# Optimization experiments

Hardware: AMD Instinct MI355X
Metric: run time of the kernel (lower is better)

## Reference

```python
import math
import jax
import jax.numpy as jnp
from jax import lax
import numpy as np

D_MODEL = 1024
BATCH = 4
SEQ = 4096
DEPTH = 2
DEC_BATCH = 128
DEC_SEQ = 1
PAST_LEN = 8192

GDN_HEADS = 4
GDN_DK = 128
GDN_DV = 128
GDN_CHUNK = 64
CONV_W = 4
LRU_WIDTH = 512
LRU_BLOCKS = 8
LRU_BW = LRU_WIDTH // LRU_BLOCKS
LRU_C = 8.0
SWA_HEADS = 16
SWA_KV_HEADS = 4
SWA_HEAD_DIM = 64
SWA_GROUP = SWA_HEADS // SWA_KV_HEADS
WINDOW = 128
REL_BUCKETS = 32
REL_MAX_DIST = 128
PEER_HEADS = 8
PEER_N_KEYS = 128
PEER_N_EXPERTS = PEER_N_KEYS ** 2
PEER_D_QUERY = 256
PEER_D_SUB = PEER_D_QUERY // 2
PEER_TOPK = 16
PEER_BLOCK = 128
DN_ALPHA = (2 * DEPTH) ** 0.25
DN_BETA = (8 * DEPTH) ** -0.25
LN_EPS = 1e-5
N_AB = (DEPTH + 1) // 2
N_C = DEPTH // 2
GDN_QK_W = GDN_HEADS * GDN_DK
GDN_V_W = GDN_HEADS * GDN_DV
GDN_CONV_CH = 2 * GDN_QK_W + GDN_V_W
AB_IN_COLS = GDN_CONV_CH + GDN_V_W + 2 * GDN_HEADS + 2 * LRU_WIDTH
AB_MIX_W = GDN_V_W + LRU_WIDTH
SWA_Q_W = SWA_HEADS * SWA_HEAD_DIM
SWA_KV_W = SWA_KV_HEADS * SWA_HEAD_DIM
C_IN_COLS = SWA_Q_W + 2 * SWA_KV_W


F32 = jnp.float32


def layer_norm(x, g, b):
    xf = x.astype(F32)
    mu = xf.mean(-1, keepdims=True)
    var = jnp.square(xf - mu).mean(-1, keepdims=True)
    return ((xf - mu) * lax.rsqrt(var + LN_EPS) * g + b).astype(x.dtype)


def causal_conv(x, w, buf, bias=None):
    xp = jnp.concatenate([buf.astype(x.dtype), x], axis=1)
    t_len = x.shape[1]
    y = sum(xp[:, i:i + t_len] * w[i] for i in range(CONV_W))
    if bias is not None:
        y = y + bias
    return y, xp[:, -(CONV_W - 1):]


def l2_normalize(x):
    return x * lax.rsqrt(jnp.sum(x * x, axis=-1, keepdims=True) + 1e-6)


def gated_delta_rule(q, k, v, g, beta, s0):
    bsz, t_len, n_h, _ = q.shape
    n_chunks = -(-t_len // GDN_CHUNK)
    pad = n_chunks * GDN_CHUNK - t_len

    def chunks(t):
        t = jnp.pad(t, [(0, 0), (0, pad)] + [(0, 0)] * (t.ndim - 2))
        t = t.reshape((bsz, n_chunks, GDN_CHUNK) + t.shape[2:])
        return jnp.moveaxis(t, 3, 1)

    q, k, v, g, beta = (chunks(t) for t in (q, k, v, g, beta))
    idx = jnp.arange(GDN_CHUNK)
    incl = idx[:, None] >= idx[None, :]
    strict = idx[:, None] > idx[None, :]
    gc = jnp.cumsum(g, axis=-1)
    decay = jnp.exp(jnp.where(incl, gc[..., :, None] - gc[..., None, :], -jnp.inf))
    kb = k * beta[..., None]
    lower = jnp.where(strict, jnp.einsum('bhncd,bhnsd->bhncs', kb, k) * decay, 0.0)
    rhs = jnp.concatenate([v * beta[..., None], kb * jnp.exp(gc)[..., None]], axis=-1)
    sol = lax.linalg.triangular_solve(lower, rhs, left_side=True, lower=True, unit_diagonal=True)
    u, w = sol[..., :GDN_DV], sol[..., GDN_DV:]
    qk = jnp.einsum('bhncd,bhnsd->bhncs', q, k) * decay

    def step(s, inp):
        q_c, k_c, u_c, w_c, gc_c, qk_c = inp
        v_new = u_c - jnp.einsum('bhcd,bhde->bhce', w_c, s)
        o = (jnp.einsum('bhcd,bhde->bhce', q_c * jnp.exp(gc_c)[..., None], s)
             + jnp.einsum('bhcs,bhse->bhce', qk_c, v_new))
        g_last = gc_c[..., -1:]
        s = (s * jnp.exp(g_last)[..., None]
             + jnp.einsum('bhcd,bhce->bhde', k_c * jnp.exp(g_last - gc_c)[..., None], v_new))
        return s, o

    xs = tuple(jnp.moveaxis(t, 2, 0) for t in (q, k, u, w, gc, qk))
    s_last, o = lax.scan(step, s0, xs)
    o = jnp.moveaxis(o, 0, 2).reshape(bsz, n_h, n_chunks * GDN_CHUNK, GDN_DV)[:, :, :t_len]
    return jnp.moveaxis(o, 1, 2), s_last


def _lru_combine(e1, e2):
    return e1[0] * e2[0], e2[0] * e1[1] + e2[1]


def rg_lru(x, h0, w_r, b_r, w_i, b_i, lam):
    bsz, t_len, _ = x.shape
    xf = x.astype(F32)
    xb = xf.reshape(bsz, t_len, LRU_BLOCKS, LRU_BW)
    r = jax.nn.sigmoid(jnp.einsum('btnc,ncd->btnd', xb, w_r).reshape(bsz, t_len, LRU_WIDTH) + b_r)
    i = jax.nn.sigmoid(jnp.einsum('btnc,ncd->btnd', xb, w_i).reshape(bsz, t_len, LRU_WIDTH) + b_i)
    log_a = -LRU_C * r * jax.nn.softplus(-lam.astype(F32))
    a = jnp.exp(log_a)
    b = jnp.sqrt(-jnp.expm1(2.0 * log_a)) * (i * xf)
    b = b.at[:, 0].add(a[:, 0] * h0.astype(F32))
    _, h = lax.associative_scan(_lru_combine, (a, b), axis=1)
    return h, h[:, -1]


def ab_mixer(x, s0, gdn_buf, h0, lru_buf, w_in, gdn_conv_w, gdn_a_log, gdn_dt_bias, gdn_norm_w,
             lru_conv_w, lru_conv_b, lru_w_r, lru_b_r, lru_w_i, lru_b_i, lru_lam, w_out):
    bsz, t_len, _ = x.shape
    proj = x @ w_in
    splits = np.cumsum([GDN_CONV_CH, GDN_V_W, GDN_HEADS, GDN_HEADS, LRU_WIDTH]).tolist()
    qkv, z, a_raw, b_raw, xr, gate = jnp.split(proj, splits, axis=-1)
    qkv, gdn_buf_new = causal_conv(qkv, gdn_conv_w, gdn_buf)
    qkv = jax.nn.silu(qkv).astype(F32)
    q, k, v = jnp.split(qkv, [GDN_QK_W, 2 * GDN_QK_W], axis=-1)
    q = l2_normalize(q.reshape(bsz, t_len, GDN_HEADS, GDN_DK)) * (GDN_DK ** -0.5)
    k = l2_normalize(k.reshape(bsz, t_len, GDN_HEADS, GDN_DK))
    v = v.reshape(bsz, t_len, GDN_HEADS, GDN_DV)
    beta = jax.nn.sigmoid(b_raw.astype(F32))
    g = -jnp.exp(gdn_a_log.astype(F32)) * jax.nn.softplus(a_raw.astype(F32) + gdn_dt_bias)
    o, s_new = gated_delta_rule(q, k, v, g, beta, s0.astype(F32))
    o = o * lax.rsqrt(jnp.mean(o * o, axis=-1, keepdims=True) + 1e-6) * gdn_norm_w
    o = o * jax.nn.silu(z.astype(F32).reshape(bsz, t_len, GDN_HEADS, GDN_DV))
    o_a = o.reshape(bsz, t_len, GDN_V_W).astype(x.dtype)
    xr, lru_buf_new = causal_conv(xr, lru_conv_w, lru_buf, lru_conv_b)
    h, h_last = rg_lru(xr, h0, lru_w_r, lru_b_r, lru_w_i, lru_b_i, lru_lam)
    o_b = (jax.nn.gelu(gate.astype(F32)) * h).astype(x.dtype)
    y = jnp.concatenate([o_a, o_b], axis=-1) @ w_out
    return y, s_new, gdn_buf_new, h_last, lru_buf_new


def t5_bucket(rel):
    n = jnp.maximum(rel, 0)
    exact = REL_BUCKETS // 2
    nf = jnp.maximum(n, 1).astype(F32)
    large = exact + (jnp.log(nf / exact) / math.log(REL_MAX_DIST / exact)
                     * (REL_BUCKETS - exact)).astype(jnp.int32)
    return jnp.where(n < exact, n, jnp.minimum(large, REL_BUCKETS - 1))


def swa_project(x, w_in, b_in):
    bsz, t_len, _ = x.shape
    proj = x @ w_in + b_in
    q, k, v = jnp.split(proj, [SWA_Q_W, SWA_Q_W + SWA_KV_W], axis=-1)
    return (q.reshape(bsz, t_len, SWA_KV_HEADS, SWA_GROUP, SWA_HEAD_DIM),
            k.reshape(bsz, t_len, SWA_KV_HEADS, SWA_HEAD_DIM),
            v.reshape(bsz, t_len, SWA_KV_HEADS, SWA_HEAD_DIM))


def banded_attention(q, k, v, qpos, kpos, rel_bias, sinks):
    n_blk, n_q = qpos.shape
    n_k = kpos.shape[1]
    rel = qpos[:, :, None] - kpos[:, None, :]
    mask = (rel >= 0) & (rel < WINDOW) & (kpos[:, None, :] >= 0)
    bias = rel_bias.astype(F32)[t5_bucket(rel)]
    bias = bias.reshape(n_blk, n_q, n_k, SWA_KV_HEADS, SWA_GROUP).transpose(0, 3, 4, 1, 2)
    logits = (jnp.einsum('bnqhgd,bnkhd->bnhgqk', q.astype(F32), k.astype(F32)) * (SWA_HEAD_DIM ** -0.5)
              + bias[None])
    logits = jnp.where(mask[None, :, None, None], logits, -jnp.inf)
    sink = sinks.astype(F32).reshape(SWA_KV_HEADS, SWA_GROUP)[None, None, :, :, None, None]
    m = jnp.maximum(logits.max(-1, keepdims=True), sink)
    p = jnp.exp(logits - m)
    probs = p / (p.sum(-1, keepdims=True) + jnp.exp(sink - m))
    return jnp.einsum('bnhgqk,bnkhd->bnqhgd', probs, v.astype(F32))


def swa_prompt(x, w_in, b_in, sinks, w_out, b_out, rel_bias):
    bsz, t_len, _ = x.shape
    q, k, v = swa_project(x, w_in, b_in)
    n_blk = t_len // WINDOW

    def key_blocks(t):
        tp = jnp.concatenate([jnp.zeros_like(t[:, :WINDOW]), t], axis=1)
        prev = tp[:, :t_len].reshape((bsz, n_blk, WINDOW) + t.shape[2:])
        cur = tp[:, WINDOW:].reshape((bsz, n_blk, WINDOW) + t.shape[2:])
        return jnp.concatenate([prev, cur], axis=2)

    base = jnp.arange(n_blk)[:, None] * WINDOW
    qpos = base + jnp.arange(WINDOW)[None, :]
    kpos = base - WINDOW + jnp.arange(2 * WINDOW)[None, :]
    qb = q.reshape(bsz, n_blk, WINDOW, SWA_KV_HEADS, SWA_GROUP, SWA_HEAD_DIM)
    o = banded_attention(qb, key_blocks(k), key_blocks(v), qpos, kpos, rel_bias, sinks)
    y = o.reshape(bsz, t_len, SWA_Q_W).astype(x.dtype) @ w_out + b_out
    return y, k[:, -WINDOW:], v[:, -WINDOW:]


def swa_sample(x, k_buf, v_buf, w_in, b_in, sinks, w_out, b_out, rel_bias):
    bsz, t_len, _ = x.shape
    q, k, v = swa_project(x, w_in, b_in)
    wb = k_buf.shape[1]
    kc = jnp.concatenate([k_buf.astype(k.dtype), k], axis=1)
    vc = jnp.concatenate([v_buf.astype(v.dtype), v], axis=1)
    qpos = (PAST_LEN + jnp.arange(t_len))[None, :]
    kpos = (PAST_LEN - wb + jnp.arange(wb + t_len))[None, :]
    o = banded_attention(q[:, None], kc[:, None], vc[:, None], qpos, kpos, rel_bias, sinks)[:, 0]
    y = o.reshape(bsz, t_len, SWA_Q_W).astype(x.dtype) @ w_out + b_out
    return y, kc[:, -wb:], vc[:, -wb:]


def peer(x, w_q, sub_keys, u_tab, v_tab):
    shp = x.shape
    t = x.reshape(-1, D_MODEL)
    n_tok = t.shape[0]
    n_blocks = -(-n_tok // PEER_BLOCK)
    t = jnp.pad(t, ((0, n_blocks * PEER_BLOCK - n_tok), (0, 0)))
# ... rest of the reference not shown
```

## Files before the change

### kernel.hip

```cpp
#include <hip/hip_runtime.h>
#include <hip/hip_cooperative_groups.h>
#include <cstdio>
#include <cstdint>
namespace cg = cooperative_groups;

namespace pg8 {
#define PG8_LAS __attribute__((address_space(3)))
typedef unsigned short bf16_t;
typedef short bf16x8 __attribute__((ext_vector_type(8)));
typedef float f32x4 __attribute__((ext_vector_type(4)));
typedef unsigned u32x4 __attribute__((ext_vector_type(4)));
constexpr int BM = 256, BK = 64, HALF = 128, HTB = HALF * BK * 2  , STAGE_BYTES = 8 * HTB, NXCD = 8, WGM = 8;

__host__ __device__ __forceinline__ int lds_byte(int r, int c) { const int st = (r >> 4) * 2 + (c >> 5), rr = r & 15, cc = c & 31, ob = rr * 64 + cc * 2; return st * 1024 + (ob ^ (((ob >> 9) & 1) << 5)); }
__host__ __device__ __forceinline__ void stage_rc(int b, int& R, int& C) { const int st = b / 1024, sb = b % 1024, swz = sb ^ (((sb >> 9) & 1) << 5); R = (st >> 1) * 16 + swz / 64; C = (st & 1) * 32 + (swz % 64) / 2; }
__host__ __device__ __forceinline__ int perm32(int rho) { const int n = rho >> 4, i = rho & 15; return 8 * (i >> 2) + 4 * n + (i & 3); }

struct Unit { int pm, pn; };
struct Gemm { const bf16_t* A; const bf16_t* Bt; int M, N, K; };

struct StaticOrder {
    int nM, nN, nwg, G, c;
    __host__ __device__ void init(int M, int N, int G_, int c_) { nM = M / BM; nN = N / BM; nwg = nM * nN; G = G_; c = c_; }
    __host__ __device__ bool next(int i, Unit& u) const {
// ... 673 lines not shown
    const float rs = rsqrtf(wave_sum(q) * (1.0f / 1024.0f) + LN_EPS);
    float o[16];
#pragma unroll
    for (int j = 0; j < 4; ++j) {
        const f32x4 g4 = *(const f32x4*)(g + lane * 16 + j * 4), b4 = *(const f32x4*)(bta + lane * 16 + j * 4);
        o[j * 4 + 0] = v[j * 4 + 0] * rs * g4.x + b4.x; o[j * 4 + 1] = v[j * 4 + 1] * rs * g4.y + b4.y; o[j * 4 + 2] = v[j * 4 + 2] * rs * g4.z + b4.z; o[j * 4 + 3] = v[j * 4 + 3] * rs * g4.w + b4.w;
        *(f32x4*)(orow + lane * 16 + j * 4) = (f32x4){o[j * 4 + 0], o[j * 4 + 1], o[j * 4 + 2], o[j * 4 + 3]};
    }
    if (obrow) {
        v4u w0, w1; w0.x = pk2(o[0], o[1]); w0.y = pk2(o[2], o[3]); w0.z = pk2(o[4], o[5]); w0.w = pk2(o[6], o[7]); w1.x = pk2(o[8], o[9]); w1.y = pk2(o[10], o[11]); w1.z = pk2(o[12], o[13]); w1.w = pk2(o[14], o[15]);
        *(v4u*)(obrow + lane * 16) = w0; *(v4u*)(obrow + lane * 16 + 8) = w1;
    }
}


__device__ __forceinline__ void peer_expert_blk(const float* __restrict__ xrow, const int* __restrict__ exr, const float* __restrict__ gar,
                                                const unsigned char* __restrict__ U, const unsigned char* __restrict__ V, const float* __restrict__ SU, const float* __restrict__ SV,
                                                const float* __restrict__ g, const float* __restrict__ bta, float* __restrict__ orow, bf16* __restrict__ obrow, int lane, int wave, float* smem) {
    const bool hi32 = (lane & 32) != 0, hi16 = (lane & 16) != 0;
    const __amdgpu_buffer_rsrc_t ursrc = __builtin_amdgcn_make_buffer_rsrc((void*)U, 0, 16384 * 1024, 0x00020000);
    const __amdgpu_buffer_rsrc_t vrsrc = __builtin_amdgcn_make_buffer_rsrc((void*)V, 0, 16384 * 1024, 0x00020000);
    const int voff = lane * 16;
    float xv[16];
#pragma unroll
    for (int j = 0; j < 4; ++j) { const f32x4 t = *(const f32x4*)(xrow + lane * 16 + j * 4); xv[j * 4 + 0] = t.x; xv[j * 4 + 1] = t.y; xv[j * 4 + 2] = t.z; xv[j * 4 + 3] = t.w; }
    const int id0 = exr[lane], id1 = exr[64 + lane];
    const float su0 = SU[id0], su1 = SU[id1];
    const float gs0 = gar[lane] * SV[id0], gs1 = gar[64 + lane] * SV[id1];
    float acc[16];
#pragma unroll
    for (int i = 0; i < 16; ++i) acc[i] = 0.f;
    v4u ua[4], va[4], ub[4], vb[4];
    const int g0 = wave * 4;
    PE_LOAD(ua, va, g0); PE_LOAD(ub, vb, g0 + 1);
    PE_COMP(ua, va, g0); PE_LOAD(ua, va, g0 + 2);
    PE_COMP(ub, vb, g0 + 1); PE_LOAD(ub, vb, g0 + 3);
    PE_COMP(ua, va, g0 + 2);
    PE_COMP(ub, vb, g0 + 3);
    float* accs = smem;
    float* sred = smem + 8192;
#pragma unroll
    for (int j = 0; j < 4; ++j) *(f32x4*)(accs + wave * 1024 + lane * 16 + j * 4) = (f32x4){acc[j * 4 + 0], acc[j * 4 + 1], acc[j * 4 + 2], acc[j * 4 + 3]};
    __syncthreads();
    const int tid = wave * 64 + lane;
    float v0 = ALPHA * xrow[tid * 2], v1 = ALPHA * xrow[tid * 2 + 1];
#pragma unroll
    for (int w = 0; w < 8; ++w) { v0 += accs[w * 1024 + tid * 2]; v1 += accs[w * 1024 + tid * 2 + 1]; }
    const float s = wave_sum(v0 + v1);
    if (lane == 0) sred[wave] = s;
    __syncthreads();
    float mean = 0.f;
#pragma unroll
    for (int w = 0; w < 8; ++w) mean += sred[w];
    mean *= (1.0f / 1024.0f);
    __syncthreads();
    const float d0 = v0 - mean, d1 = v1 - mean;
    const float q = wave_sum(d0 * d0 + d1 * d1);
    if (lane == 0) sred[wave] = q;
    __syncthreads();
    float var = 0.f;
#pragma unroll
    for (int w = 0; w < 8; ++w) var += sred[w];
    const float rs = rsqrtf(var * (1.0f / 1024.0f) + LN_EPS);
    const float o0 = d0 * rs * g[tid * 2] + bta[tid * 2], o1 = d1 * rs * g[tid * 2 + 1] + bta[tid * 2 + 1];
    *(float2*)(orow + tid * 2) = make_float2(o0, o1);
    if (obrow) *(unsigned*)(obrow + tid * 2) = pk2(o0, o1);
    __syncthreads();
}

__device__ __forceinline__ void row_to_fp8_sliced(const float* __restrict__ xrow, unsigned char* __restrict__ tab, int r, float* __restrict__ scale, int lane) {
    f32x4 v[4]; float am = 0.f;
#pragma unroll
    for (int j = 0; j < 4; ++j) { v[j] = *(const f32x4*)(xrow + lane * 16 + j * 4); am = fmaxf(am, fmaxf(fmaxf(fabsf(v[j].x), fabsf(v[j].y)), fmaxf(fabsf(v[j].z), fabsf(v[j].w)))); }
    am = wave_max(am);
    const float s = am > 0.f ? am * (1.0f / 448.0f) : 1.0f, inv = 1.0f / s;
    v4u o; unsigned w;
    w = 0u; w = __builtin_amdgcn_cvt_pk_fp8_f32(v[0].x * inv, v[0].y * inv, w, false); w = __builtin_amdgcn_cvt_pk_fp8_f32(v[0].z * inv, v[0].w * inv, w, true); o.x = w;
    w = 0u; w = __builtin_amdgcn_cvt_pk_fp8_f32(v[1].x * inv, v[1].y * inv, w, false); w = __builtin_amdgcn_cvt_pk_fp8_f32(v[1].z * inv, v[1].w * inv, w, true); o.y = w;
    w = 0u; w = __builtin_amdgcn_cvt_pk_fp8_f32(v[2].x * inv, v[2].y * inv, w, false); w = __builtin_amdgcn_cvt_pk_fp8_f32(v[2].z * inv, v[2].w * inv, w, true); o.z = w;
    w = 0u; w = __builtin_amdgcn_cvt_pk_fp8_f32(v[3].x * inv, v[3].y * inv, w, false); w = __builtin_amdgcn_cvt_pk_fp8_f32(v[3].z * inv, v[3].w * inv, w, true); o.w = w;
    *(v4u*)(tab + ((size_t)(lane >> 3) * 16384 + r) * 128 + (lane & 7) * 16) = o;
    if (lane == 0) *scale = s;
}
__device__ __forceinline__ void peer_u_pass(const bf16* __restrict__ xrow, const int* __restrict__ exr, const unsigned char* __restrict__ U8x, float* __restrict__ pd, int x, int lane) {
    const int e8 = lane >> 3, c = lane & 7;
    f32x2_t xp[8];
#pragma unroll
    for (int j = 0; j < 2; ++j) { const v4u t = *(const v4u*)(xrow + x * 128 + c * 16 + j * 8);
        xp[j * 4 + 0] = (f32x2_t){bflo(t.x), bfhi(t.x)}; xp[j * 4 + 1] = (f32x2_t){bflo(t.y), bfhi(t.y)}; xp[j * 4 + 2] = (f32x2_t){bflo(t.z), bfhi(t.z)}; xp[j * 4 + 3] = (f32x2_t){bflo(t.w), bfhi(t.w)}; }
    const __amdgpu_buffer_rsrc_t ursrc = __builtin_amdgcn_make_buffer_rsrc((void*)U8x, 0, 16384 * 128, 0x00020000);
    v4u wa[8], wb[8];
    float d[16];
    int ids[16];
#pragma unroll
    for (int j = 0; j < 4; ++j) { const v4u t = *(const v4u*)(exr + e8 * 16 + j * 4); ids[j * 4 + 0] = (int)t.x; ids[j * 4 + 1] = (int)t.y; ids[j * 4 + 2] = (int)t.z; ids[j * 4 + 3] = (int)t.w; }
#pragma unroll
    for (int g = 0; g < 8; ++g) wa[g] = __builtin_amdgcn_raw_buffer_load_b128(ursrc, ids[g] * 128 + c * 16, 0, 0);
#pragma unroll
    for (int g = 0; g < 8; ++g) wb[g] = __builtin_amdgcn_raw_buffer_load_b128(ursrc, ids[8 + g] * 128 + c * 16, 0, 0);
#define PU_DOT1(w_, k_) do { a_ = __builtin_elementwise_fma(__builtin_amdgcn_cvt_pk_f32_fp8((w_), false), xp[(k_) * 2], a_); a_ = __builtin_elementwise_fma(__builtin_amdgcn_cvt_pk_f32_fp8((w_), true), xp[(k_) * 2 + 1], a_); } while (0)
#pragma unroll
    for (int g = 0; g < 8; ++g) { f32x2_t a_ = (f32x2_t){0.f, 0.f}; PU_DOT1(wa[g].x, 0); PU_DOT1(wa[g].y, 1); PU_DOT1(wa[g].z, 2); PU_DOT1(wa[g].w, 3); d[g] = a_.x + a_.y; }
#pragma unroll
    for (int g = 0; g < 8; ++g) { f32x2_t a_ = (f32x2_t){0.f, 0.f}; PU_DOT1(wb[g].x, 0); PU_DOT1(wb[g].y, 1); PU_DOT1(wb[g].z, 2); PU_DOT1(wb[g].w, 3); d[8 + g] = a_.x + a_.y; }
#pragma unroll
    for (int g = 0; g < 16; ++g) { d[g] += DPPF(d[g], 0xB1, 0xf); d[g] += DPPF(d[g], 0x4E, 0xf); d[g] += DPPF(d[g], 0x141, 0xf); }
    if (c == 0) {
#pragma unroll
        for (int j = 0; j < 4; ++j) *(f32x4*)(pd + e8 * 16 + j * 4) = (f32x4){d[j * 4 + 0], d[j * 4 + 1], d[j * 4 + 2], d[j * 4 + 3]};
    }
}
#define PV_LOAD(VB, grp) do { _Pragma("unroll") for (int i_ = 0; i_ < 4; ++i_) { const int e_ = (grp) * 4 + i_; \
        const int id_ = __builtin_amdgcn_readlane(e_ < 64 ? id0 : id1, e_ & 63); \
        VB[i_] = __builtin_amdgcn_raw_buffer_load_b128(vrsrc, voff, (unsigned)id_ * 1024u, 0); } } while (0)
#define PV_COMP(VB, grp) do { _Pragma("unroll") for (int i_ = 0; i_ < 4; ++i_) { const int e_ = (grp) * 4 + i_; \
        const float cf_ = __uint_as_float(__builtin_amdgcn_readlane(__float_as_uint(e_ < 64 ? cf0 : cf1), e_ & 63)); \
        PE_AXPY4(VB[i_].x, 0); PE_AXPY4(VB[i_].y, 1); PE_AXPY4(VB[i_].z, 2); PE_AXPY4(VB[i_].w, 3); } } while (0)
#define PV_COEFS() \
    const int id0 = exr[lane], id1 = exr[64 + lane]; \
    float dot0 = 0.f, dot1 = 0.f; \
    { const int p0 = lane, p1 = 64 + lane;        \
      _Pragma("unroll") for (int x_ = 0; x_ < 8; ++x_) { dot0 += pdt[(size_t)x_ * NT * 128 + p0]; dot1 += pdt[(size_t)x_ * NT * 128 + p1]; } } \
    const float cf0 = gar[lane] * SV[id0] * geluf_(SU[id0] * dot0), cf1 = gar[64 + lane] * SV[id1] * geluf_(SU[id1] * dot1);
__device__ __forceinline__ void peer_v_w(const float* __restrict__ xrow, const int* __restrict__ exr, const float* __restrict__ gar, const float* __restrict__ pdt,
                                         const unsigned char* __restrict__ V, const float* __restrict__ SU, const float* __restrict__ SV,
                                         const float* __restrict__ g, const float* __restrict__ bta, float* __restrict__ orow, bf16* __restrict__ obrow, int lane) {
    const __amdgpu_buffer_rsrc_t vrsrc = __builtin_amdgcn_make_buffer_rsrc((void*)V, 0, 16384 * 1024, 0x00020000);
    const int voff = lane * 16;
    PV_COEFS()
    float acc[16];
#pragma unroll
    for (int i = 0; i < 16; ++i) acc[i] = 0.f;
    v4u va[4], vb[4], vc[4];
    PV_LOAD(va, 0); PV_LOAD(vb, 1);
#pragma unroll 1
    for (int grp = 0; grp < 30; grp += 3) {
        PV_LOAD(vc, grp + 2);
        PV_COMP(va, grp);
        PV_LOAD(va, grp + 3);
        PV_COMP(vb, grp + 1);
        PV_LOAD(vb, grp + 4);
        PV_COMP(vc, grp + 2);
    }
    PV_COMP(va, 30); PV_COMP(vb, 31);
    float xv[16];
#pragma unroll
    for (int j = 0; j < 4; ++j) { const f32x4 t = *(const f32x4*)(xrow + lane * 16 + j * 4); xv[j * 4 + 0] = t.x; xv[j * 4 + 1] = t.y; xv[j * 4 + 2] = t.z; xv[j * 4 + 3] = t.w; }
    float v[16]; float s = 0.f;
#pragma unroll
    for (int i = 0; i < 16; ++i) { v[i] = ALPHA * xv[i] + acc[i]; s += v[i]; }
    const float mean = wave_sum(s) * (1.0f / 1024.0f); float q = 0.f;
#pragma unroll
    for (int i = 0; i < 16; ++i) { v[i] -= mean; q += v[i] * v[i]; }
    const float rs = rsqrtf(wave_sum(q) * (1.0f / 1024.0f) + LN_EPS);
    float o[16];
#pragma unroll
    for (int j = 0; j < 4; ++j) {
        const f32x4 g4 = *(const f32x4*)(g + lane * 16 + j * 4), b4 = *(const f32x4*)(bta + lane * 16 + j * 4);
        o[j * 4 + 0] = v[j * 4 + 0] * rs * g4.x + b4.x; o[j * 4 + 1] = v[j * 4 + 1] * rs * g4.y + b4.y; o[j * 4 + 2] = v[j * 4 + 2] * rs * g4.z + b4.z; o[j * 4 + 3] = v[j * 4 + 3] * rs * g4.w + b4.w;
        *(f32x4*)(orow + lane * 16 + j * 4) = (f32x4){o[j * 4 + 0], o[j * 4 + 1], o[j * 4 + 2], o[j * 4 + 3]};
    }
    if (obrow) {
        v4u w0, w1; w0.x = pk2(o[0], o[1]); w0.y = pk2(o[2], o[3]); w0.z = pk2(o[4], o[5]); w0.w = pk2(o[6], o[7]); w1.x = pk2(o[8], o[9]); w1.y = pk2(o[10], o[11]); w1.z = pk2(o[12], o[13]); w1.w = pk2(o[14], o[15]);
        *(v4u*)(obrow + lane * 16) = w0; *(v4u*)(obrow + lane * 16 + 8) = w1;
    }
}
__device__ __forceinline__ void peer_v_blk(const float* __restrict__ xrow, const int* __restrict__ exr, const float* __restrict__ gar, const float* __restrict__ pdt,
                                           const unsigned char* __restrict__ V, const float* __restrict__ SU, const float* __restrict__ SV,
                                           const float* __restrict__ g, const float* __restrict__ bta, float* __restrict__ orow, bf16* __restrict__ obrow, int lane, int wave, float* smem) {
    const __amdgpu_buffer_rsrc_t vrsrc = __builtin_amdgcn_make_buffer_rsrc((void*)V, 0, 16384 * 1024, 0x00020000);
    const int voff = lane * 16;
    PV_COEFS()
    float acc[16];
#pragma unroll
    for (int i = 0; i < 16; ++i) acc[i] = 0.f;
    v4u va[4], vb[4], vc[4], vd[4];
    PV_LOAD(va, wave * 4); PV_LOAD(vb, wave * 4 + 1); PV_LOAD(vc, wave * 4 + 2); PV_LOAD(vd, wave * 4 + 3);
    PV_COMP(va, wave * 4); PV_COMP(vb, wave * 4 + 1); PV_COMP(vc, wave * 4 + 2); PV_COMP(vd, wave * 4 + 3);
    float* accs = smem;
    float* sred = smem + 8192;
#pragma unroll
    for (int j = 0; j < 4; ++j) *(f32x4*)(accs + wave * 1024 + lane * 16 + j * 4) = (f32x4){acc[j * 4 + 0], acc[j * 4 + 1], acc[j * 4 + 2], acc[j * 4 + 3]};
    __syncthreads();
    const int tid = wave * 64 + lane;
    float v0 = ALPHA * xrow[tid * 2], v1 = ALPHA * xrow[tid * 2 + 1];
#pragma unroll
    for (int w = 0; w < 8; ++w) { v0 += accs[w * 1024 + tid * 2]; v1 += accs[w * 1024 + tid * 2 + 1]; }
    const float s = wave_sum(v0 + v1);
    if (lane == 0) sred[wave] = s;
    __syncthreads();
    float mean = 0.f;
#pragma unroll
// ... 977 lines not shown
    float* PD = (float*)(ws + WS_P);
    bf16* KEYSB = (bf16*)(ws + WS_KEYS); bf16* WRT = (bf16*)(ws + WS_WGT); bf16* WIT = WRT + 8 * 64 * 64;
    float* HEND = (float*)(ws + WS_HEND); float* PEND = HEND + 4 * 64 * 512; float* CIN = PEND + 4 * 64 * 512;
    float* R_A = (float*)(ws + WS_A); float* R_B = (float*)(ws + WS_B); float* R_O = (float*)(ws + WS_O);
    bf16* XRES = (bf16*)(ws + WS_X1);
    float* R_G = (float*)(ws + WS_G); float* R_BETA = (float*)(ws + WS_BETA); float* R_GATE = (float*)(ws + WS_GATE); int* R_EXP = (int*)(ws + WS_EXP);

    for (int u = tid; u < (LDS_BYTES - RING_BYTES) / 4; u += NTH) ((unsigned*)(lds + RING_BYTES))[u] = 0u;
    __syncthreads();
    XcdBarrier bar = xcd_barrier_post((unsigned*)(ws + WS_CTL), (volatile LAS unsigned*)((LAS unsigned char*)lds + MISC_OFF) + 8);
#define GRID_BAR() do { xcd_barrier(bar); asm volatile("" : "+v"(tid)); lane = tid & 63; } while (0)
#define PHASE_LOOP(n) for (int vb = b0; vb < (n); vb += nb)
#define PHASE_END __syncthreads()
#define GEMM_PHASE_M(Mrows, EPI, Aptr, Btptr, Nn, ...) do { pg8::Gemm g_{(const pg8::bf16_t*)(Aptr), (const pg8::bf16_t*)(Btptr), (Mrows), (Nn), D}; pg8::StaticOrder S_; S_.init((Mrows), (Nn), nb, b0); \
        pg8::EPI E_{__VA_ARGS__}; pg8::gemm_phase<pg8::EPI, pg8::StaticOrder, true, true>((PG8_LAS unsigned char*)lds, g_, S_, E_); } while (0)
#define GEMM_PHASE(EPI, Aptr, Btptr, Nn, ...) GEMM_PHASE_M(MP, EPI, Aptr, Btptr, Nn, __VA_ARGS__)
#define GEMM_PHASE_SPLIT(Aptr, Btptr, Nn, Optr, biasptr) do { GEMM_PHASE_M(NP, EpiStoreBf16, Aptr, Btptr, Nn, Optr, Nn, biasptr, NP, Nn); \
        for (int p_ = b0; p_ < 8 * ((Nn) / 64); p_ += nb) sample_gemm_piece(Aptr, Btptr, biasptr, Optr, Nn, p_, lds); } while (0)

    {
        float* scr = smem + wave * 4096;
        const int gw = b0 * NWAVES + wave, NGW = nb * NWAVES;
        constexpr int I_AB = 16 * 97, I_OUT = 16 * 32, I_Q = 16 * 64, I_INC = 16 * 48;
        constexpr int NITEMS = I_AB + I_OUT + 2 * I_Q + I_INC + I_OUT;
        for (int it = gw; it < NITEMS; it += NGW) {
            int r = it;
            if (r < I_AB) { p0_transpose_item(w_in_ab, D, ABN, WAB_T, scr, r, lane); continue; } r -= I_AB;
            if (r < I_OUT) { p0_transpose_item(w_out_ab, D, D, WOUT_T, scr, r, lane); continue; } r -= I_OUT;
            if (r < I_Q) { p0_transpose_item(peer_w_q, D, 2048, WQ0_T, scr, r, lane); continue; } r -= I_Q;
            if (r < I_Q) { p0_transpose_item(peer_w_q + (size_t)D * 2048, D, 2048, WQ1_T, scr, r, lane); continue; } r -= I_Q;
            if (r < I_INC) { p0_transpose_item(w_in_c, D, CN, WINC_T, scr, r, lane); continue; } r -= I_INC;
            p0_transpose_item(w_out_c, D, D, WOUTC_T, scr, r, lane);
        }
        for (int it = b0 * NTH + tid; it < 2 * 8 * 64 * 8; it += nb * NTH) {
            const int gsel = it >> 12, nn = (it >> 9) & 7, dd = (it >> 3) & 63, c8 = (it & 7) * 8;
            const float* wsrc = (gsel ? lru_w_i : lru_w_r) + ((size_t)nn * 64 + c8) * 64 + dd;
            v4u o; o.x = pk2(wsrc[0], wsrc[64]); o.y = pk2(wsrc[128], wsrc[192]); o.z = pk2(wsrc[256], wsrc[320]); o.w = pk2(wsrc[384], wsrc[448]);
            *(v4u*)((gsel ? WIT : WRT) + ((size_t)nn * 64 + dd) * 64 + c8) = o;
        }
        for (int m = gw; m < MP + (ABNP - 97 * 32); m += NGW) {
            if (m < MP) row_to_bf16(m < NP ? x_prompt + (size_t)m * D : (m < NT ? x_sample + (size_t)(m - NP) * D : nullptr), ABUF + (size_t)m * D, lane);
            else row_to_bf16(nullptr, WAB_T + (size_t)(97 * 32 + (m - MP)) * D, lane);
        }
    }
    GRID_BAR();
    if (ma.out == nullptr) grid.sync();
    GEMM_PHASE(EpiStoreBf16, ABUF, WAB_T, ABNP, PROJ, ABN, nullptr, NT, ABN);
    GRID_BAR();
    constexpr int NSPLIT = 28, A_LRU = 4 * NSPLIT, A_GDN = 16 * NSPLIT, B_LRU = 4 * (64 - NSPLIT), B_GDN = 16 * (64 - NSPLIT);
    { AbPrepArgs pa;
      pa.PROJ = PROJ; pa.st_gdn_conv = state_gdn_conv; pa.st_lru_conv = state_lru_conv;
      pa.gdn_conv_w = gdn_conv_w; pa.a_log = gdn_a_log; pa.dt_bias = gdn_dt_bias;
      pa.lru_conv_w = lru_conv_w; pa.lru_conv_b = lru_conv_b; pa.w_r = lru_w_r; pa.b_r = lru_b_r; pa.w_i = lru_w_i; pa.b_i = lru_b_i; pa.lam = lru_lam;
      pa.QKV = R_Q; pa.G = R_G; pa.BETA = R_BETA; pa.LA = R_A; pa.LB = R_B;
      pa.p_gdn_conv = o_p_gdn_conv; pa.p_lru_conv = o_p_lru_conv; pa.s_gdn_conv = o_s_gdn_conv; pa.s_lru_conv = o_s_lru_conv;
      for (int v = b0; v < A_LRU + NS + A_GDN; v += nb) {
          if (v < A_LRU) { lru_prep_unit2(PROJ, lru_conv_w, lru_conv_b, WRT, WIT, lru_b_r, lru_b_i, lru_lam, R_B, R_A, HEND, PEND, o_p_lru_conv, (v / NSPLIT) * 64 + (v % NSPLIT), lds); PHASE_END; }
          else if (v < A_LRU + NS) { ab_prep(pa, NP + (v - A_LRU), smem); PHASE_END; }
          else { const int i = v - A_LRU - NS, h_ = i & 3, n_ = (i >> 2) % NSPLIT, b_ = (i >> 2) / NSPLIT;
                 gdn_prep_unit(PROJ, gdn_conv_w, gdn_a_log, gdn_dt_bias, cbuf, o_p_gdn_conv, (b_ * 64 + n_) * 4 + h_, lds); }
      } }
    GRID_BAR();
    f32x4 seqS[2]; int seqcur = 0;
    const int seq_p = (b0 & 7) + 8 * (b0 >> 5), seq_s = (b0 >> 3) & 3;
    if (b0 < 64) gdn_seq<0, NSPLIT>(cbuf, R_O, o_p_gdn, seq_p >> 2, seq_p & 3, seq_s, lds, seqS, seqcur);
    else for (int v = b0 - 64; v < B_LRU + B_GDN; v += nb - 64) {
        if (v < B_LRU) { lru_prep_unit2(PROJ, lru_conv_w, lru_conv_b, WRT, WIT, lru_b_r, lru_b_i, lru_lam, R_B, R_A, HEND, PEND, o_p_lru_conv, (v / (64 - NSPLIT)) * 64 + NSPLIT + (v % (64 - NSPLIT)), lds); PHASE_END; }
        else { const int i = v - B_LRU, h_ = i & 3, n_ = NSPLIT + (i >> 2) % (64 - NSPLIT), b_ = (i >> 2) / (64 - NSPLIT);
               gdn_prep_unit(PROJ, gdn_conv_w, gdn_a_log, gdn_dt_bias, cbuf, o_p_gdn_conv, (b_ * 64 + n_) * 4 + h_, lds); }
    }
    GRID_BAR();
    if (b0 < 64) gdn_seq<NSPLIT, 64>(cbuf, R_O, o_p_gdn, seq_p >> 2, seq_p & 3, seq_s, lds, seqS, seqcur);
    else if (b0 < 68) lru_carry(HEND, PEND, CIN, o_p_lru, b0 - 64);
    else {
        for (int v = b0 - 68; v < 2048 + 128; v += nb - 68) {
            if (v < 2048) gdn_scan(R_Q, R_G, R_BETA, state_gdn, R_O, o_s_gdn, NP, 1, v & 3, (v >> 2) & 3, v >> 4, smem);
            else lru_scan(R_A, R_B, state_lru, o_s_lru, NP, 1, NS, v - 2048);
            PHASE_END;
        }
        const int gw2 = (b0 - 68) * NWAVES + wave, NGW2 = (nb - 68) * NWAVES;
        for (int m = gw2; m < 512; m += NGW2) row_to_bf16(peer_keys + (size_t)m * D, KEYSB + (size_t)m * D, lane);
        for (int m = gw2; m < 4 * 16384; m += NGW2) {
            const int k = m >> 14, r = m & 16383;
            row_to_fp8_sliced(((k & 1) ? peer_v : peer_u) + ((size_t)(k >> 1) * 16384 + r) * D, TAB8 + (size_t)k * 16384 * D, r, TSC + m, lane);
        }
    }
    GRID_BAR();
    PHASE_LOOP(NT / 8) { ab_mix_w(PROJ, R_O, R_B, R_A, CIN, gdn_norm_w, ABUF, vb * 8 + wave, lane); }
    GRID_BAR();
    GEMM_PHASE_SPLIT(ABUF, WOUT_T, D, Yb, (const float*)nullptr);
    GRID_BAR();
    PHASE_LOOP(NT / 8) { const int t = vb * 8 + wave;
        ln_res_w<false>(t < NP ? x_prompt + (size_t)t * D : x_sample + (size_t)(t - NP) * D, Yb + (size_t)t * D, ln_mix_g, ln_mix_b, ABUF + (size_t)t * D, lane); }
    GRID_BAR();
    GEMM_PHASE_SPLIT(ABUF, WQ0_T, 2048, Qb, (const float*)nullptr);
    GRID_BAR();
    if ((nb & 7) == 0) { peer_topk_stage_keys(KEYSB, b0 & 7, lds); PHASE_LOOP((NT / 64) * 8) { peer_topk4(Qb, R_EXP, R_GATE, vb >> 3, vb & 7, lds); } }
    else PHASE_LOOP((NT / 64) * 8) { peer_topk_stage_keys(KEYSB, vb & 7, lds); peer_topk4(Qb, R_EXP, R_GATE, vb >> 3, vb & 7, lds); }
    GRID_BAR();
    asm volatile("" : "+v"(tid)); lane = tid & 63;
    for (int tg = b0 >> 3; tg < NT / 8; tg += nb >> 3) { const int t = tg * 8 + wave, x = b0 & 7;
        peer_u_pass(ABUF + (size_t)t * D, R_EXP + (size_t)t * 128, TAB8 + (size_t)x * 16384 * 128, PD + ((size_t)x * NT + t) * 128, x, lane); }
    GRID_BAR();
    PHASE_LOOP(NT / 8) { const int t = vb * 8 + wave; peer_xk(R_EXP + (size_t)t * 128, R_GATE + (size_t)t * 128, PD + (size_t)t * 128, TSC, TSC + 16384, lane); }
    GRID_BAR();
    for (int tg = b0 >> 3; tg < NT / 8; tg += nb >> 3) { const int t = tg * 8 + wave, x = b0 & 7;
        peer_v_slice(R_EXP + (size_t)t * 128, R_GATE + (size_t)t * 128, TAB8 + (size_t)16384 * D + (size_t)x * 16384 * 128, OUTS + (size_t)t * D + x * 128, lane); }
    GRID_BAR();
    PHASE_LOOP(NT / 8) { const int t = vb * 8 + wave; peer_xc(ABUF + (size_t)t * D, OUTS + (size_t)t * D, ln_ffn_g, ln_ffn_b, nullptr, ABUF + (size_t)t * D, XRES + (size_t)t * D, lane); }
    GRID_BAR();

    GEMM_PHASE(EpiStoreBf16, ABUF, WINC_T, CN, PCb, CN, b_in_c, NT, CN);
    GRID_BAR();
    PHASE_LOOP(1024 + 256 + (NB * 128 + NS * 128) / 2) {
        if (vb < 1024) attn_unit(PCb, rel_bias, swa_sinks, ABUF, vb, lds);
        else if (vb < 1280) swa_attn_sample(PCb, cache_k, cache_v, rel_bias, swa_sinks, ABUF, (vb - 1024) * 8 + wave, lane);
        else swa_kv_out2(PCb, cache_k, cache_v, o_p_k, o_p_v, o_s_k, o_s_v, vb - 1280);
    }
    GRID_BAR();
    GEMM_PHASE_SPLIT(ABUF, WOUTC_T, D, Yb, b_out_c);
    GRID_BAR();
    PHASE_LOOP(NT / 8) { const int t = vb * 8 + wave;
        ln_res_w<true>(XRES + (size_t)t * D, Yb + (size_t)t * D, ln_mix_g + D, ln_mix_b + D, ABUF + (size_t)t * D, lane); }
    GRID_BAR();
    GEMM_PHASE_SPLIT(ABUF, WQ1_T, 2048, Qb, (const float*)nullptr);
    GRID_BAR();
    if ((nb & 7) == 0) { peer_topk_stage_keys(KEYSB + (size_t)8 * 2 * 128 * 128, b0 & 7, lds); PHASE_LOOP((NT / 64) * 8) { peer_topk4(Qb, R_EXP, R_GATE, vb >> 3, vb & 7, lds); } }
    else PHASE_LOOP((NT / 64) * 8) { peer_topk_stage_keys(KEYSB + (size_t)8 * 2 * 128 * 128, vb & 7, lds); peer_topk4(Qb, R_EXP, R_GATE, vb >> 3, vb & 7, lds); }
    GRID_BAR();
    asm volatile("" : "+v"(tid)); lane = tid & 63;
    for (int tg = b0 >> 3; tg < NT / 8; tg += nb >> 3) { const int t = tg * 8 + wave, x = b0 & 7;
        peer_u_pass(ABUF + (size_t)t * D, R_EXP + (size_t)t * 128, TAB8 + (size_t)2 * 16384 * D + (size_t)x * 16384 * 128, PD + ((size_t)x * NT + t) * 128, x, lane); }
    GRID_BAR();
    PHASE_LOOP(NT / 8) { const int t = vb * 8 + wave; peer_xk(R_EXP + (size_t)t * 128, R_GATE + (size_t)t * 128, PD + (size_t)t * 128, TSC + 2 * 16384, TSC + 3 * 16384, lane); }
    GRID_BAR();
    for (int tg = b0 >> 3; tg < NT / 8; tg += nb >> 3) { const int t = tg * 8 + wave, x = b0 & 7;
        peer_v_slice(R_EXP + (size_t)t * 128, R_GATE + (size_t)t * 128, TAB8 + (size_t)3 * 16384 * D + (size_t)x * 16384 * 128, OUTS + (size_t)t * D + x * 128, lane); }
    GRID_BAR();
    PHASE_LOOP(NT / 8) { const int t = vb * 8 + wave; peer_xc(ABUF + (size_t)t * D, OUTS + (size_t)t * D, ln_ffn_g + D, ln_ffn_b + D, o_y + (size_t)t * D, nullptr, nullptr, lane); }
}
}

extern "C" void kernel_launch(void* const* d_in, const int* in_sizes, int n_in,
                              void* d_out, int out_size, void* d_ws, size_t ws_size,
                              hipStream_t stream) {
    static int grid_blocks = 0;
    if (!grid_blocks) {
        int dev = 0, cus = 0, per_cu = 0;
        (void)hipGetDevice(&dev);
        (void)hipDeviceGetAttribute(&cus, hipDeviceAttributeMultiprocessorCount, dev);
        if (hipFuncSetAttribute((const void*)fwd_megakernel, hipFuncAttributeMaxDynamicSharedMemorySize, LDS_BYTES) != hipSuccess) { fprintf(stderr, "hipFuncSetAttribute failed\n"); grid_blocks = -1; return; }
        (void)hipOccupancyMaxActiveBlocksPerMultiprocessor(&per_cu, (const void*)fwd_megakernel, NTH, LDS_BYTES);
        if (per_cu < 1) { fprintf(stderr, "occupancy query says %d blocks per CU\n", per_cu); grid_blocks = -1; return; }
        if (cus * per_cu < 256) { fprintf(stderr, "this kernel needs 256 co-resident workgroups (device reports %d CUs x %d)\n", cus, per_cu); grid_blocks = -1; return; }
        grid_blocks = 256;
    }
    if (grid_blocks < 0) return;
    (void)hipMemsetAsync((char*)d_ws + WS_CTL, 0, CTL_ZERO_BYTES, stream);
    MegaArgs ma{};
    for (int i = 0; i < 35; ++i) ma.in[i] = (const float*)d_in[i];
    ma.out = (float*)d_out;
    ma.ws = (unsigned char*)d_ws;
    void* args[] = {&ma};
    hipError_t e = hipLaunchCooperativeKernel((void*)fwd_megakernel, dim3(grid_blocks), dim3(NTH), args, LDS_BYTES, stream);
    if (e != hipSuccess) fprintf(stderr, "cooperative launch failed: %s (grid %d)\n", hipGetErrorString(e), grid_blocks);
}
```

Baseline: 1.947 ms.

## Quantize PEER U table to int8 and software-pipeline the U pass with sdot4

The PEER U expert table is now quantized to per-row int8 instead of fp8. Activations are quantized to int8 per 128-column slice on the fly, so the U-pass dot products use integer sdot4 instructions instead of fp8-to-f32 conversion plus FMA. The per-token U pass is also rewritten as a double-buffered loop that prefetches the next token's expert ids and rows while computing the current one. This trades conversion ALU work and exposed gather latency for extra activation quantization error and higher register pressure.

Result: faster. 1.897 ms (-2.6%).

```diff
diff --git a/kernel.hip b/kernel.hip
--- a/kernel.hip
+++ b/kernel.hip
@@ -779,6 +779,18 @@
     *(v4u*)(tab + ((size_t)(lane >> 3) * 16384 + r) * 128 + (lane & 7) * 16) = o;
     if (lane == 0) *scale = s;
 }
+__device__ __forceinline__ void row_to_i8_sliced(const float* __restrict__ xrow, unsigned char* __restrict__ tab, int r, float* __restrict__ scale, int lane) {
+    f32x4 v[4]; float am = 0.f;
+#pragma unroll
+    for (int j = 0; j < 4; ++j) { v[j] = *(const f32x4*)(xrow + lane * 16 + j * 4); am = fmaxf(am, fmaxf(fmaxf(fabsf(v[j].x), fabsf(v[j].y)), fmaxf(fabsf(v[j].z), fabsf(v[j].w)))); }
+    am = wave_max(am);
+    const float s = am > 0.f ? am * (1.0f / 127.0f) : 1.0f, inv = 1.0f / s;
+    v4u o;
+#define I8PK(q_) (((unsigned)(int)rintf((q_).x * inv) & 0xffu) | (((unsigned)(int)rintf((q_).y * inv) & 0xffu) << 8) | (((unsigned)(int)rintf((q_).z * inv) & 0xffu) << 16) | (((unsigned)(int)rintf((q_).w * inv) & 0xffu) << 24))
+    o.x = I8PK(v[0]); o.y = I8PK(v[1]); o.z = I8PK(v[2]); o.w = I8PK(v[3]);
+    *(v4u*)(tab + ((size_t)(lane >> 3) * 16384 + r) * 128 + (lane & 7) * 16) = o;
+    if (lane == 0) *scale = s;
+}
 __device__ __forceinline__ void peer_u_pass(const bf16* __restrict__ xrow, const int* __restrict__ exr, const unsigned char* __restrict__ U8x, float* __restrict__ pd, int x, int lane) {
     const int e8 = lane >> 3, c = lane & 7;
     f32x2_t xp[8];
@@ -805,6 +817,41 @@
     if (c == 0) {
 #pragma unroll
         for (int j = 0; j < 4; ++j) *(f32x4*)(pd + e8 * 16 + j * 4) = (f32x4){d[j * 4 + 0], d[j * 4 + 1], d[j * 4 + 2], d[j * 4 + 3]};
+    }
+}
+#define PUL_IDS(I, k_) do { const int t_ = ((tg0 + ((k_) < nit ? (k_) : nit - 1) * tgstep) * 8 + wave); _Pragma("unroll") for (int j = 0; j < 4; ++j) I[j] = *(const v4u*)(EXPp + (size_t)t_ * 128 + e8 * 16 + j * 4); } while (0)
+#define PUL_ROWS(R, X, I, k_) do { const int t_ = ((tg0 + ((k_) < nit ? (k_) : nit - 1) * tgstep) * 8 + wave); \
+        X[0] = *(const v4u*)(XBp + (size_t)t_ * D + x * 128 + c * 16); X[1] = *(const v4u*)(XBp + (size_t)t_ * D + x * 128 + c * 16 + 8); \
+        _Pragma("unroll") for (int j = 0; j < 4; ++j) { R[j * 4 + 0] = __builtin_amdgcn_raw_buffer_load_b128(ursrc, (int)I[j].x * 128 + c * 16, 0, 0); R[j * 4 + 1] = __builtin_amdgcn_raw_buffer_load_b128(ursrc, (int)I[j].y * 128 + c * 16, 0, 0); \
+            R[j * 4 + 2] = __builtin_amdgcn_raw_buffer_load_b128(ursrc, (int)I[j].z * 128 + c * 16, 0, 0); R[j * 4 + 3] = __builtin_amdgcn_raw_buffer_load_b128(ursrc, (int)I[j].w * 128 + c * 16, 0, 0); } } while (0)
+#define PUL_COMP(R, X, k_) do { float xf_[16]; \
+        _Pragma("unroll") for (int j = 0; j < 2; ++j) { xf_[j * 8 + 0] = bflo(X[j].x); xf_[j * 8 + 1] = bfhi(X[j].x); xf_[j * 8 + 2] = bflo(X[j].y); xf_[j * 8 + 3] = bfhi(X[j].y); xf_[j * 8 + 4] = bflo(X[j].z); xf_[j * 8 + 5] = bfhi(X[j].z); xf_[j * 8 + 6] = bflo(X[j].w); xf_[j * 8 + 7] = bfhi(X[j].w); } \
+          \
+        float am_ = 0.f; _Pragma("unroll") for (int i = 0; i < 16; ++i) am_ = fmaxf(am_, fabsf(xf_[i])); \
+        am_ = fmaxf(am_, DPPF(am_, 0xB1, 0xf)); am_ = fmaxf(am_, DPPF(am_, 0x4E, 0xf)); am_ = fmaxf(am_, DPPF(am_, 0x141, 0xf)); \
+        const float sx_ = am_ > 0.f ? am_ * (1.0f / 127.0f) : 1.0f, ix_ = 1.0f / sx_; \
+        int xq_[4]; \
+        _Pragma("unroll") for (int j = 0; j < 4; ++j) xq_[j] = (int)(((unsigned)(int)rintf(xf_[j * 4 + 0] * ix_) & 0xffu) | (((unsigned)(int)rintf(xf_[j * 4 + 1] * ix_) & 0xffu) << 8) | (((unsigned)(int)rintf(xf_[j * 4 + 2] * ix_) & 0xffu) << 16) | (((unsigned)(int)rintf(xf_[j * 4 + 3] * ix_) & 0xffu) << 24)); \
+        float d[16]; \
+        _Pragma("unroll") for (int g = 0; g < 16; ++g) { int a_ = __builtin_amdgcn_sdot4((int)R[g].x, xq_[0], 0, false); a_ = __builtin_amdgcn_sdot4((int)R[g].y, xq_[1], a_, false); a_ = __builtin_amdgcn_sdot4((int)R[g].z, xq_[2], a_, false); a_ = __builtin_amdgcn_sdot4((int)R[g].w, xq_[3], a_, false); d[g] = (float)a_; } \
+        _Pragma("unroll") for (int g = 0; g < 16; ++g) { d[g] += DPPF(d[g], 0xB1, 0xf); d[g] += DPPF(d[g], 0x4E, 0xf); d[g] += DPPF(d[g], 0x141, 0xf); d[g] *= sx_; } \
+        if (c == 0 && (k_) < nit) { float* pd_ = PDx + (size_t)((tg0 + (k_) * tgstep) * 8 + wave) * 128 + e8 * 16; \
+            _Pragma("unroll") for (int j = 0; j < 4; ++j) *(f32x4*)(pd_ + j * 4) = (f32x4){d[j * 4 + 0], d[j * 4 + 1], d[j * 4 + 2], d[j * 4 + 3]}; } } while (0)
+__device__ __forceinline__ void peer_u_loop(const bf16* __restrict__ XBp, const int* __restrict__ EXPp, const unsigned char* __restrict__ U8x, float* __restrict__ PDx, int x, int tg0, int tgstep, int nit, int wave, int lane) {
+    const int e8 = lane >> 3, c = lane & 7;
+    const __amdgpu_buffer_rsrc_t ursrc = __builtin_amdgcn_make_buffer_rsrc((void*)U8x, 0, 16384 * 128, 0x00020000);
+    v4u ra[16], rb[16], xa[2], xb[2], i0[4], i1[4];
+    PUL_IDS(i0, 0);
+    PUL_ROWS(ra, xa, i0, 0);
+    PUL_IDS(i1, 1);
+#pragma unroll 1
+    for (int k = 0; k < nit; k += 2) {
+        PUL_ROWS(rb, xb, i1, k + 1);
+        PUL_IDS(i0, k + 2);
+        PUL_COMP(ra, xa, k);
+        PUL_ROWS(ra, xa, i0, k + 2);
+        PUL_IDS(i1, k + 3);
+        PUL_COMP(rb, xb, k + 1);
     }
 }
 #define PV_LOAD(VB, grp) do { _Pragma("unroll") for (int i_ = 0; i_ < 4; ++i_) { const int e_ = (grp) * 4 + i_; \
@@ -1948,7 +1995,8 @@
         for (int m = gw2; m < 512; m += NGW2) row_to_bf16(peer_keys + (size_t)m * D, KEYSB + (size_t)m * D, lane);
         for (int m = gw2; m < 4 * 16384; m += NGW2) {
             const int k = m >> 14, r = m & 16383;
-            row_to_fp8_sliced(((k & 1) ? peer_v : peer_u) + ((size_t)(k >> 1) * 16384 + r) * D, TAB8 + (size_t)k * 16384 * D, r, TSC + m, lane);
+            if (k & 1) row_to_fp8_sliced(peer_v + ((size_t)(k >> 1) * 16384 + r) * D, TAB8 + (size_t)k * 16384 * D, r, TSC + m, lane);
+            else row_to_i8_sliced(peer_u + ((size_t)(k >> 1) * 16384 + r) * D, TAB8 + (size_t)k * 16384 * D, r, TSC + m, lane);
         }
     }
     GRID_BAR();
@@ -1965,8 +2013,8 @@
     else PHASE_LOOP((NT / 64) * 8) { peer_topk_stage_keys(KEYSB, vb & 7, lds); peer_topk4(Qb, R_EXP, R_GATE, vb >> 3, vb & 7, lds); }
     GRID_BAR();
     asm volatile("" : "+v"(tid)); lane = tid & 63;
-    for (int tg = b0 >> 3; tg < NT / 8; tg += nb >> 3) { const int t = tg * 8 + wave, x = b0 & 7;
-        peer_u_pass(ABUF + (size_t)t * D, R_EXP + (size_t)t * 128, TAB8 + (size_t)x * 16384 * 128, PD + ((size_t)x * NT + t) * 128, x, lane); }
+    { const int x = b0 & 7, tg0 = b0 >> 3, tgstep = nb >> 3, nit = (NT / 8 - tg0 + tgstep - 1) / tgstep;
+      peer_u_loop(ABUF, R_EXP, TAB8 + (size_t)x * 16384 * 128, PD + (size_t)x * NT * 128, x, tg0, tgstep, nit, wave, lane); }
     GRID_BAR();
     PHASE_LOOP(NT / 8) { const int t = vb * 8 + wave; peer_xk(R_EXP + (size_t)t * 128, R_GATE + (size_t)t * 128, PD + (size_t)t * 128, TSC, TSC + 16384, lane); }
     GRID_BAR();
@@ -1995,8 +2043,8 @@
     else PHASE_LOOP((NT / 64) * 8) { peer_topk_stage_keys(KEYSB + (size_t)8 * 2 * 128 * 128, vb & 7, lds); peer_topk4(Qb, R_EXP, R_GATE, vb >> 3, vb & 7, lds); }
     GRID_BAR();
     asm volatile("" : "+v"(tid)); lane = tid & 63;
-    for (int tg = b0 >> 3; tg < NT / 8; tg += nb >> 3) { const int t = tg * 8 + wave, x = b0 & 7;
-        peer_u_pass(ABUF + (size_t)t * D, R_EXP + (size_t)t * 128, TAB8 + (size_t)2 * 16384 * D + (size_t)x * 16384 * 128, PD + ((size_t)x * NT + t) * 128, x, lane); }
+    { const int x = b0 & 7, tg0 = b0 >> 3, tgstep = nb >> 3, nit = (NT / 8 - tg0 + tgstep - 1) / tgstep;
+      peer_u_loop(ABUF, R_EXP, TAB8 + (size_t)2 * 16384 * D + (size_t)x * 16384 * 128, PD + (size_t)x * NT * 128, x, tg0, tgstep, nit, wave, lane); }
     GRID_BAR();
     PHASE_LOOP(NT / 8) { const int t = vb * 8 + wave; peer_xk(R_EXP + (size_t)t * 128, R_GATE + (size_t)t * 128, PD + (size_t)t * 128, TSC + 2 * 16384, TSC + 3 * 16384, lane); }
     GRID_BAR();
```
